# Kernel tuning notes

Measured on AMD Instinct MI355X. Metric: run time of the kernel, lower is better.

Reference implementation:

```python
"""Hybrid bidirectional encoder block (1 layer): parallel head groups (Hymba-style) of a
bidirectional Mamba-2 SSD mixer and a multi-scale PoolFormer-style pooling mixer. Both read the
same RMS-normalised input through ONE combined input projection and share ONE output projection.
This is followed by a gated conv-MLP channel mixer. Sandwich RMSNorm wraps every sub-layer, and a
Gemma-3n-style per-layer input embedding is added last.

Inputs:  x (BATCH, SEQ, D_MODEL) float32, p (DEPTH, BATCH, SEQ, 256) float32, plus per-layer
         parameters stacked along a leading DEPTH axis.
Output:  (BATCH, SEQ, D_MODEL)
"""
import jax, jax.numpy as jnp
from jax import lax
import numpy as np

D_MODEL = 2048
BATCH = 1
SEQ = 8192
DEPTH = 1

D_MIX = D_MODEL
D_SSD = D_MIX // 2
SSD_HEAD_DIM = 64
SSD_HEADS = D_SSD // SSD_HEAD_DIM
SSD_GROUPS = 2
SSD_HEADS_PER_GROUP = SSD_HEADS // SSD_GROUPS
SSD_STATE = 128
SSD_CONV = 5
SSD_CHUNK = 128
SSD_CONV_DIM = D_SSD + 2 * SSD_GROUPS * SSD_STATE
D_POOL = D_MIX - D_SSD
POOL_WINDOWS = (2, 4, 8, 16)
POOL_GROUPS = len(POOL_WINDOWS)
POOL_GROUP_DIM = D_POOL // POOL_GROUPS
D_IN_PROJ = D_SSD + SSD_CONV_DIM + 2 * SSD_HEADS + D_POOL
D_FF = 5632
FFN_CONV = 3
D_PLE = 256
EPS = 1e-6


F32 = jnp.float32


def rmsnorm(x, g):
    xf = x.astype(F32)
    y = xf * lax.rsqrt(jnp.mean(xf * xf, axis=-1, keepdims=True) + EPS)
    return (y * g.astype(F32)).astype(x.dtype)


def dwconv_centred(u, w, bias):
    """Depthwise centred conv over positions. u (b,L,C), w (K,C) with K odd, bias (C,)."""
    k = w.shape[0]
    L = u.shape[1]
    half = k // 2
    up = jnp.pad(u, ((0, 0), (half, half), (0, 0)))
    wf = w.astype(u.dtype)
    y = up[:, 0:L] * wf[0]
    for j in range(1, k):
        y = y + up[:, j:j + L] * wf[j]
    return y + bias.astype(u.dtype)


def ssd_scan(xs, dt, a, bm, cm):
    """Chunked Mamba-2 SSD scan (one direction, left-to-right).
    xs (b,L,g,e,p), dt (b,L,g,e) > 0, a (g,e) < 0, bm/cm (b,L,g,n). Returns (b,L,g,e,p) f32."""
    b, L, g, e, pdim = xs.shape
    n = bm.shape[-1]
    c = L // SSD_CHUNK
    q = SSD_CHUNK
    xdt = (xs.astype(F32) * dt[..., None]).reshape(b, c, q, g, e, pdim)
    da = jnp.moveaxis((dt * a).reshape(b, c, q, g, e), 2, -1)
    acum = jnp.cumsum(da, axis=-1)
    bmc = bm.astype(F32).reshape(b, c, q, g, n)
    cmc = cm.astype(F32).reshape(b, c, q, g, n)
    causal = jnp.tril(jnp.ones((q, q), dtype=bool))
    seg = acum[..., :, None] - acum[..., None, :]
    decay = jnp.exp(jnp.where(causal, seg, -jnp.inf))
    cb = jnp.einsum("bclgn,bcsgn->bcgls", cmc, bmc)
    y_diag = jnp.einsum("bcgls,bcgels,bcsgep->bclgep", cb, decay, xdt)
    decay_to_end = jnp.exp(acum[..., -1:] - acum)
    states = jnp.einsum("bclgn,bcgel,bclgep->bcgepn", bmc, decay_to_end, xdt)
    chunk_decay = jnp.exp(acum[..., -1])

    def step(h, inp):
        s, d = inp
        return h * d[..., None, None] + s, h

    h0 = jnp.zeros((b, g, e, pdim, n), F32)
    _, h_in = lax.scan(step, h0, (jnp.moveaxis(states, 1, 0), jnp.moveaxis(chunk_decay, 1, 0)))
    h_in = jnp.moveaxis(h_in, 0, 1)
    y_off = jnp.einsum("bclgn,bcgepn,bcgel->bclgep", cmc, h_in, jnp.exp(acum))
    return (y_diag + y_off).reshape(b, L, g, e, pdim)


def ssd_mixer(z, xbc, dt_raw, conv_w, conv_b, dt_bias, a_log, d_skip, norm_w):
    """Bidirectional Mamba-2 SSD head group. z (b,L,D_SSD), xbc (b,L,SSD_CONV_DIM), dt_raw (b,L,2H)."""
    b, L, _ = z.shape
    G, E = SSD_GROUPS, SSD_HEADS_PER_GROUP
    xbc = jax.nn.silu(dwconv_centred(xbc, conv_w, conv_b))
    xs, bm, cm = jnp.split(xbc, [D_SSD, D_SSD + G * SSD_STATE], axis=-1)
    xs = xs.reshape(b, L, G, E, SSD_HEAD_DIM)
    bm = bm.reshape(b, L, G, SSD_STATE)
    cm = cm.reshape(b, L, G, SSD_STATE)
    dt = jax.nn.softplus(dt_raw.astype(F32).reshape(b, L, 2, SSD_HEADS) + dt_bias.astype(F32))
    dt = dt.reshape(b, L, 2, G, E)
    a = (-jnp.exp(a_log.astype(F32))).reshape(2, G, E)
    flip = lambda t: jnp.flip(t, axis=1)
    y_fwd = ssd_scan(xs, dt[:, :, 0], a[0], bm, cm)
    y_bwd = flip(ssd_scan(flip(xs), flip(dt[:, :, 1]), a[1], flip(bm), flip(cm)))
    y = y_fwd + y_bwd + xs.astype(F32) * d_skip.astype(F32).reshape(G, E)[:, :, None]
    y = y.reshape(b, L, D_SSD) * jax.nn.silu(z.astype(F32))
    y = y.reshape(b, L, G, D_SSD // G)
    y = y * lax.rsqrt(jnp.mean(y * y, axis=-1, keepdims=True) + EPS)
    return (y.reshape(b, L, D_SSD) * norm_w.astype(F32)).astype(z.dtype)


def pool_mixer(u, w, scale):
    """Multi-scale centred mean pooling minus identity, per-group linear map, per-channel scale.
    u (b,L,D_POOL), w (POOL_GROUPS, cg, cg), scale (D_POOL,)."""
    b, L, _ = u.shape
    uf = u.astype(F32).reshape(b, L, POOL_GROUPS, POOL_GROUP_DIM)
    cs = jnp.concatenate([jnp.zeros((b, 1, POOL_GROUPS, POOL_GROUP_DIM), F32),
                          jnp.cumsum(uf, axis=1)], axis=1)
    t = jnp.arange(L)
    means = []
    for gi, k in enumerate(POOL_WINDOWS):
        lo = jnp.clip(t - k // 2, 0, L)
        hi = jnp.clip(t + (k - k // 2), 0, L)
        csg = cs[:, :, gi]
        cnt = (hi - lo).astype(F32)[None, :, None]
        means.append((csg[:, hi] - csg[:, lo]) / cnt)
    mixed = jnp.stack(means, axis=2) - uf
    y = jnp.einsum("blgc,gcd->blgd", mixed, w.astype(F32))
    return (y.reshape(b, L, D_POOL) * scale.astype(F32)).astype(u.dtype)


def conv_glu(hn, w_up, conv_w, conv_b, w_down):
    up = hn @ w_up
    gate, val = jnp.split(up, 2, axis=-1)
    gate = dwconv_centred(gate, conv_w, conv_b)
    return (jax.nn.gelu(gate, approximate=True) * val) @ w_down


def setup_inputs(seed: int = 0) -> dict:
    key = jax.random.key(seed)
    ks = jax.random.split(key, 24)
    nrm = lambda k, shape, s: jax.random.normal(k, shape, F32) * s
    gain = lambda k: 1.0 + 0.02 * jax.random.normal(k, (DEPTH, D_MODEL), F32)
    dt0 = jnp.exp(jax.random.uniform(ks[6], (DEPTH, 2, SSD_HEADS), F32,
                                     np.log(1e-3).astype(np.float32), np.log(1e-1).astype(np.float32)))
    dt_bias = dt0 + jnp.log(-jnp.expm1(-dt0))
    return {
        "x": jax.random.normal(ks[0], (BATCH, SEQ, D_MODEL), F32),
        "p": jax.random.normal(ks[1], (DEPTH, BATCH, SEQ, D_PLE), F32),
        "mix_norm_pre": gain(ks[2]),
        "mix_norm_post": gain(ks[3]),
        "w_in": nrm(ks[4], (DEPTH, D_MODEL, D_IN_PROJ), D_MODEL ** -0.5),
        "ssd_conv_w": nrm(ks[5], (DEPTH, SSD_CONV, SSD_CONV_DIM), SSD_CONV ** -0.5),
        "ssd_conv_b": nrm(ks[7], (DEPTH, SSD_CONV_DIM), 0.02),
        "ssd_dt_bias": dt_bias,
        "ssd_a_log": jnp.log(jax.random.uniform(ks[8], (DEPTH, 2, SSD_HEADS), F32, 1.0, 16.0)),
        "ssd_d": 1.0 + 0.1 * jax.random.normal(ks[9], (DEPTH, SSD_HEADS), F32),
        "ssd_norm": 1.0 + 0.02 * jax.random.normal(ks[10], (DEPTH, D_SSD), F32),
        "pool_w": nrm(ks[11], (DEPTH, POOL_GROUPS, POOL_GROUP_DIM, POOL_GROUP_DIM), POOL_GROUP_DIM ** -0.5),
        "pool_scale": 1.0 + 0.1 * jax.random.normal(ks[12], (DEPTH, D_POOL), F32),
        "w_out": nrm(ks[13], (DEPTH, D_MIX, D_MODEL), D_MIX ** -0.5),
        "ffn_norm_pre": gain(ks[14]),
        "ffn_norm_post": gain(ks[15]),
        "w_ffn_up": nrm(ks[16], (DEPTH, D_MODEL, 2 * D_FF), D_MODEL ** -0.5),
        "ffn_conv_w": nrm(ks[17], (DEPTH, FFN_CONV, D_FF), FFN_CONV ** -0.5),
        "ffn_conv_b": nrm(ks[18], (DEPTH, D_FF), 0.02),
        "w_ffn_down": nrm(ks[19], (DEPTH, D_FF, D_MODEL), D_FF ** -0.5),
        "ple_norm_pre": gain(ks[20]),
        "w_ple_gate": nrm(ks[21], (DEPTH, D_MODEL, D_MODEL), D_MODEL ** -0.5),
        "w_ple": nrm(ks[22], (DEPTH, D_PLE, D_MODEL), D_PLE ** -0.5),
        "ple_norm_post": gain(ks[23]),
    }


def reference(x, p, mix_norm_pre, mix_norm_post, w_in, ssd_conv_w, ssd_conv_b, ssd_dt_bias,
              ssd_a_log, ssd_d, ssd_norm, pool_w, pool_scale, w_out, ffn_norm_pre, ffn_norm_post,
              w_ffn_up, ffn_conv_w, ffn_conv_b, w_ffn_down, ple_norm_pre, w_ple_gate, w_ple,
              ple_norm_post):
    h = x
    split_at = [D_SSD, D_SSD + SSD_CONV_DIM, D_SSD + SSD_CONV_DIM + 2 * SSD_HEADS]
    for i in range(DEPTH):
        hn = rmsnorm(h, mix_norm_pre[i])
        proj = hn @ w_in[i]
        z, xbc, dt_raw, u = jnp.split(proj, split_at, axis=-1)
        y_ssd = ssd_mixer(z, xbc, dt_raw, ssd_conv_w[i], ssd_conv_b[i], ssd_dt_bias[i],
                          ssd_a_log[i], ssd_d[i], ssd_norm[i])
        y_pool = pool_mixer(u, pool_w[i], pool_scale[i])
        mix = jnp.concatenate([y_ssd, y_pool], axis=-1) @ w_out[i]
        h = h + rmsnorm(mix, mix_norm_post[i])
        hn = rmsnorm(h, ffn_norm_pre[i])
        ff = conv_glu(hn, w_ffn_up[i], ffn_conv_w[i], ffn_conv_b[i], w_ffn_down[i])
        h = h + rmsnorm(ff, ffn_norm_post[i])
        gate = jax.nn.sigmoid(rmsnorm(h, ple_norm_pre[i]) @ w_ple_gate[i])
        h = h + rmsnorm(gate * (p[i] @ w_ple[i]), ple_norm_post[i])
    return h
```

## Files before the change

kernel.hip:

```cpp
#include <hip/hip_runtime.h>
#include <hip/hip_cooperative_groups.h>
#include <cstdio>
#include <cstdint>
namespace cg = cooperative_groups;

namespace pg8 {
#define PG8_LAS __attribute__((address_space(3)))
typedef unsigned short bf16_t;
typedef short bf16x8 __attribute__((ext_vector_type(8)));
typedef float f32x4 __attribute__((ext_vector_type(4)));
typedef unsigned u32x4 __attribute__((ext_vector_type(4)));
typedef unsigned u32x2 __attribute__((ext_vector_type(2)));
constexpr int BM = 256, BK = 64, HALF = 128, HTB = HALF * BK * 2  , STAGE_BYTES = 8 * HTB, NXCD = 8, WGM = 8;

__host__ __device__ __forceinline__ int lds_byte(int r, int c) { const int st = (r >> 4) * 2 + (c >> 5), rr = r & 15, cc = c & 31, ob = rr * 64 + cc * 2; return st * 1024 + (ob ^ (((ob >> 9) & 1) << 5)); }
__host__ __device__ __forceinline__ void stage_rc(int b, int& R, int& C) { const int st = b / 1024, sb = b % 1024, swz = sb ^ (((sb >> 9) & 1) << 5); R = (st >> 1) * 16 + swz / 64; C = (st & 1) * 32 + (swz % 64) / 2; }
__host__ __device__ __forceinline__ int perm32(int rho) { const int n = rho >> 4, i = rho & 15; return 8 * (i >> 2) + 4 * n + (i & 3); }

struct Unit { int pm, pn; };
struct Gemm { const bf16_t* A; const bf16_t* Bt; int lda, ldb, K, a_pn_off;
    __device__ __forceinline__ const char* a_ptr(const Unit& u) const { return (const char*)(A + (size_t)u.pm * BM * lda + (size_t)u.pn * a_pn_off); }
    __device__ __forceinline__ const char* b_ptr(const Unit& u) const { return (const char*)(Bt + (size_t)u.pn * BM * ldb); }
};

// ... 225 lines not shown
        if (!has_next) break;
#pragma unroll
        for (int a = 0; a < 2; ++a)
#pragma unroll
            for (int b = 0; b < 2; ++b)
#pragma unroll
                for (int m = 0; m < 4; ++m)
#pragma unroll
                    for (int n = 0; n < 2; ++n) acc[a][b][m][n] = (f32x4){0.f, 0.f, 0.f, 0.f};
        cur = nxt; cA = nA; cB = nB; ++ui;
        if constexpr (ALIGN_EPI) { if (wr == 1) PG8_BAR; }
    }
    PG8_WAIT_V(0);
    if constexpr (!ALIGN_EPI) { if (wr == 0) PG8_BAR; }
    PG8_BAR;
    if constexpr (Epi::AFTER_DRAIN) { E.fused(acc, cur, wr, wc, fr, fq, lds, wid, lane); S.done(cur); }
#undef PG8_SA
#undef PG8_SB
#undef PG8_STAGE
#undef PG8_LDA
#undef PG8_LDB
#undef PG8_MMA
#undef PG8_WAIT_V
#undef PG8_WAIT_L
#undef PG8_BAR
#undef PG8_SCHED
}
}

constexpr int NWAVES = 8;
constexpr int L = 8192, DM = 2048, DSSD = 1024, NH = 16, NCH = 64  , DFF = 5632, DPLE = 256;
constexpr int NPROJ = 3584;
constexpr int NPROJ_PAD = 3840;
constexpr float EPS = 1e-6f;
#ifndef MK_N_LAUNCHES
#define MK_N_LAUNCHES 1
#endif
constexpr int N_PHASES = 14;
#ifndef DUP_MASK
#define DUP_MASK 0u
#endif

constexpr size_t MiB = 1u << 20;
constexpr size_t WS_WDOWN = 1 * MiB, WS_WUP = 23 * MiB, WS_HN = 67 * MiB, WS_PP = 99 * MiB, WS_WGATE = 131 * MiB, WS_WPLE = 139 * MiB, WS_WPOOL = 140 * MiB;
constexpr size_t WS_UP = 141 * MiB;
constexpr size_t WS_WIN = 141 * MiB, WS_WOUT = 156 * MiB, WS_PROJ = 164 * MiB, WS_YCAT = 224 * MiB, WS_MIXED = 256 * MiB, WS_XST = 272 * MiB;
constexpr size_t WS_BM = 288 * MiB, WS_BMT = 292 * MiB, WS_CM = 296 * MiB, WS_TAB = 300 * MiB, WS_DTRAW = 302 * MiB, WS_HIN = 304 * MiB, WS_PBF = 336 * MiB;
constexpr size_t WS_STATES = 67 * MiB;
constexpr size_t WS_MIX = 256 * MiB;
constexpr size_t WS_FF = 23 * MiB;
constexpr size_t WS_ACT = 141 * MiB;
constexpr size_t WS_EDGE = 229 * MiB;
constexpr size_t WS_HN3 = 234 * MiB, WS_T = 266 * MiB;
constexpr size_t WS_END = 340 * MiB;

constexpr int LDS_BYTES = 155648;
constexpr int LDS_XCH = 131072, LDS_MISC = 155648 - 256;
constexpr int CW_BAR = 4096;
constexpr size_t CTL_ZERO_BYTES = 65536;

#define LAS __attribute__((address_space(3)))
typedef unsigned short bf16;
typedef unsigned v4u __attribute__((ext_vector_type(4)));
typedef unsigned v2u __attribute__((ext_vector_type(2)));
typedef float f32x4 __attribute__((ext_vector_type(4)));
typedef float f32x2 __attribute__((ext_vector_type(2)));
typedef short bf16x8 __attribute__((ext_vector_type(8)));
#define LDS_WAIT() asm volatile("s_waitcnt lgkmcnt(0)" ::: "memory")
__device__ __forceinline__ unsigned f2bf(float f) { unsigned u = __builtin_bit_cast(unsigned, f); return (u + 0x7fffu + ((u >> 16) & 1u)) >> 16; }
__device__ __forceinline__ unsigned pk2(float lo, float hi) { return f2bf(lo) | (f2bf(hi) << 16); }
__device__ __forceinline__ float bf2f(bf16 b) { return __uint_as_float((unsigned)b << 16); }
__device__ __forceinline__ float bflo(unsigned u) { return __uint_as_float(u << 16); }
__device__ __forceinline__ float bfhi(unsigned u) { return __uint_as_float(u & 0xffff0000u); }
__device__ __forceinline__ float wave_sum(float v) {
#pragma unroll
    for (int o = 1; o < 64; o <<= 1) v += __shfl_xor(v, o);
    return v;
}
__device__ __forceinline__ float dot4(f32x4 a) { return (a.x * a.x + a.y * a.y) + (a.z * a.z + a.w * a.w); }

#define XB_TMO      128
#define XB_XCNT(j)  (256  + 64 * (j))
#define XB_XSUB(j)  (1280 + 64 * (j))
#define XB_XGEN(j)  (2304 + 64 * (j))
#define XB_TOP      3328
#define XB_TOPGEN   3392
#define XCD_BAR_WORDS 3456
#define XB_SPIN_CAP (1u << 18)

__device__ __forceinline__ unsigned xb_ld(unsigned* p)              { return __hip_atomic_load(p, __ATOMIC_RELAXED, __HIP_MEMORY_SCOPE_AGENT); }
__device__ __forceinline__ unsigned xb_add(unsigned* p, unsigned v) { return __hip_atomic_fetch_add(p, v, __ATOMIC_RELAXED, __HIP_MEMORY_SCOPE_AGENT); }
__device__ __forceinline__ unsigned xb_xcc_id() { return (unsigned)__builtin_amdgcn_s_getreg((3 << 11) | 20) & 0xFu; }
#define XB_SPIN(cond, bar) do { unsigned _sp = 0; while (cond) { __builtin_amdgcn_s_sleep(1); \
    if ((++_sp & 255u) == 0u) { if (xb_ld(&(bar)[XB_TMO])) break; if (_sp > XB_SPIN_CAP) { atomicAdd(&(bar)[XB_TMO], 1u); break; } } } } while (0)

struct XcdBarrier {
    unsigned* bar; unsigned x;
    volatile LAS unsigned* st;
};

__device__ __forceinline__ XcdBarrier xcd_barrier_post(unsigned* bar, volatile LAS unsigned* st) {
    XcdBarrier b; b.bar = bar; b.x = xb_xcc_id(); b.st = st;
    if (threadIdx.x == 0) (void)xb_add(&bar[XB_XCNT(b.x)], 1u);
    return b;
}
__device__ __forceinline__ void xcd_barrier_complete(unsigned* bar, unsigned x, unsigned& nloc, unsigned& nx) {
    const unsigned G = gridDim.x * gridDim.y * gridDim.z;
    unsigned sum, cnt, mine, sp = 0u;
    for (;;) {
        sum = 0u; cnt = 0u; mine = 0u;
#pragma unroll
        for (unsigned j = 0; j < 16; ++j) { const unsigned c = xb_ld(&bar[XB_XCNT(j)]); sum += c; cnt += (c > 0u) ? 1u : 0u; mine = (j == x) ? c : mine; }
        if (sum == G) break;
        __builtin_amdgcn_s_sleep(1);
        if ((++sp & 255u) == 0u) { if (xb_ld(&bar[XB_TMO])) break; if (sp > XB_SPIN_CAP) { atomicAdd(&bar[XB_TMO], 1u); break; } }
    }
    nloc = mine > 0u ? mine : 1u; nx = cnt > 0u ? cnt : 1u;
}

__device__ __forceinline__ void xcd_barrier(const XcdBarrier& b) {
    asm volatile("s_waitcnt vmcnt(0)" ::: "memory");
    __syncthreads();
    if (threadIdx.x == 0) {
        unsigned* bar = b.bar;
        __builtin_amdgcn_s_waitcnt(0);
        unsigned nloc = b.st[0], nx = b.st[1];
        if (nloc == 0u) { xcd_barrier_complete(bar, b.x, nloc, nx); b.st[0] = nloc; b.st[1] = nx; }
        const unsigned old = xb_add(&bar[XB_XSUB(b.x)], 1u);
        const unsigned gen = old / nloc;
        if (old + 1u == (gen + 1u) * nloc) {
            __builtin_amdgcn_fence(__ATOMIC_RELEASE, "agent");
            asm volatile("s_waitcnt vmcnt(0)" ::: "memory");
            const unsigned og = xb_add(&bar[XB_TOP], 1u);
            const unsigned tg = og / nx;
            if (og + 1u == (tg + 1u) * nx) xb_add(&bar[XB_TOPGEN], 1u);
            else XB_SPIN(xb_ld(&bar[XB_TOPGEN]) == tg, bar);
            __builtin_amdgcn_fence(__ATOMIC_ACQUIRE, "agent");
            xb_add(&bar[XB_XGEN(b.x)], 1u);
            asm volatile("s_waitcnt vmcnt(0)" ::: "memory");
        } else {
            XB_SPIN(xb_ld(&bar[XB_XGEN(b.x)]) == gen, bar);
            __builtin_amdgcn_fence(__ATOMIC_ACQUIRE, "agent");
            asm volatile("s_waitcnt vmcnt(0)" ::: "memory");
        }
    }
    __syncthreads();
}

struct Ptrs {
    const float *x, *p, *mix_norm_pre, *mix_norm_post, *w_in, *ssd_conv_w, *ssd_conv_b, *ssd_dt_bias, *ssd_a_log, *ssd_d, *ssd_norm, *pool_w, *pool_scale, *w_out,
        *ffn_norm_pre, *ffn_norm_post, *w_ffn_up, *ffn_conv_w, *ffn_conv_b, *w_ffn_down, *ple_norm_pre, *w_ple_gate, *w_ple, *ple_norm_post;
    float* out; unsigned char* ws;
};

__device__ __forceinline__ void p0_transpose_item(const float* W, int N, bf16* WT, int ldt, int drow0, int k0, int n0, const float* scale, LAS float* scr, int lane) {
#pragma unroll 8
    for (int i = 0; i < 32; ++i) { const int kk = 2 * i + (lane >> 5); scr[kk * 33 + (lane & 31)] = W[(size_t)(k0 + kk) * N + n0 + (lane & 31)]; }
    LDS_WAIT(); asm volatile("" ::: "memory");
    const int c = lane & 7;
#pragma unroll
    for (int j = 0; j < 4; ++j) { const int n = (lane >> 3) + 8 * j; const LAS float* s = scr + (8 * c) * 33 + n; const float sc = scale ? scale[n0 + n] : 1.f;
        v4u o; o.x = pk2(s[0 * 33] * sc, s[1 * 33] * sc); o.y = pk2(s[2 * 33] * sc, s[3 * 33] * sc); o.z = pk2(s[4 * 33] * sc, s[5 * 33] * sc); o.w = pk2(s[6 * 33] * sc, s[7 * 33] * sc);
        *(v4u*)(WT + (size_t)(drow0 + n) * ldt + k0 + 8 * c) = o; }
    LDS_WAIT(); asm volatile("" ::: "memory");
}
__device__ __forceinline__ void rms_row_to_bf16(const float* xrow, const float* g, bf16* orow, int lane) {
    const f32x4* xr = (const f32x4*)xrow + lane; f32x4 v[8]; float s = 0.f;
#pragma unroll
    for (int j = 0; j < 8; ++j) { v[j] = xr[64 * j]; s += dot4(v[j]); }
    const float r = 1.f / sqrtf(wave_sum(s) * (1.f / DM) + EPS);
#pragma unroll
    for (int j = 0; j < 8; ++j) { const f32x4 gv = ((const f32x4*)g)[lane + 64 * j]; const f32x4 o = v[j] * r * gv;
        *(v2u*)(orow + (size_t)(lane + 64 * j) * 4) = (v2u){pk2(o.x, o.y), pk2(o.z, o.w)}; }
}
__device__ __forceinline__ void p0_prologue(const Ptrs& P, LAS unsigned char* lds, int G, int wave, int lane) {
    LAS float* scr = (LAS float*)(lds + wave * 16384);
    const int gw = blockIdx.x * NWAVES + wave, NGW = G * NWAVES;
    bf16* w_inT = (bf16*)(P.ws + WS_WIN); bf16* w_outT = (bf16*)(P.ws + WS_WOUT); bf16* w_upT = (bf16*)(P.ws + WS_WUP); bf16* w_downT = (bf16*)(P.ws + WS_WDOWN);
    bf16* w_gateT = (bf16*)(P.ws + WS_WGATE); bf16* w_pleT = (bf16*)(P.ws + WS_WPLE); bf16* w_poolT = (bf16*)(P.ws + WS_WPOOL);
    constexpr int I_IN = 32 * 113, I_OUT = 32 * 64, I_UP = 32 * 352, I_DOWN = 88 * 64, I_GATE = 32 * 64, I_PLE = 4 * 64, I_POOL = 4 * 32;
    constexpr int NITEMS = I_IN + I_OUT + I_UP + I_DOWN + I_GATE + I_PLE + I_POOL;
    for (int it = gw; it < NITEMS; it += NGW) {
        int r = it;
        if (r < I_IN) { const int kb = r / 113, nb = r % 113; const int drow = nb < 80 ? nb * 32 : (nb == 80 ? 3584 : (nb - 1) * 32);
            p0_transpose_item(P.w_in, 3616, w_inT, DM, drow, kb * 64, nb * 32, nullptr, scr, lane); continue; } r -= I_IN;
        if (r < I_OUT) { const int kb = r / 64, nb = r % 64; p0_transpose_item(P.w_out, DM, w_outT, DM, nb * 32, kb * 64, nb * 32, nullptr, scr, lane); continue; } r -= I_OUT;
        if (r < I_UP) { const int kb = r / 352, nb = r % 352; const int isv = nb >= 176, c0 = (nb - isv * 176) * 32; const int drow = (c0 >> 7) * 256 + isv * 128 + (c0 & 127);
            p0_transpose_item(P.w_ffn_up, 2 * DFF, w_upT, DM, drow, kb * 64, nb * 32, nullptr, scr, lane); continue; } r -= I_UP;
        if (r < I_DOWN) { const int kb = r / 64, nb = r % 64; p0_transpose_item(P.w_ffn_down, DM, w_downT, DFF, nb * 32, kb * 64, nb * 32, nullptr, scr, lane); continue; } r -= I_DOWN;
        if (r < I_GATE) { const int kb = r / 64, nb = r % 64; p0_transpose_item(P.w_ple_gate, DM, w_gateT, DM, nb * 32, kb * 64, nb * 32, nullptr, scr, lane); continue; } r -= I_GATE;
        if (r < I_PLE) { const int kb = r / 64, nb = r % 64; p0_transpose_item(P.w_ple, DM, w_pleT, DPLE, nb * 32, kb * 64, nb * 32, nullptr, scr, lane); continue; } r -= I_PLE;
        { const int gi = r / 32, q = r % 32, kb = q / 8, nb = q % 8;
          p0_transpose_item(P.pool_w + (size_t)gi * 65536, 256, w_poolT + (size_t)gi * 65536, 256, nb * 32, kb * 64, nb * 32, P.pool_scale + gi * 256, scr, lane); }
    }
    { v4u* zp = (v4u*)(w_inT + (size_t)3616 * DM); const int nz = 224 * DM * 2 / 16;
      for (int i = gw * 64 + lane; i < nz; i += NGW * 64) zp[i] = (v4u){0u, 0u, 0u, 0u}; }
    { const f32x4* ps = (const f32x4*)P.p; v2u* pd = (v2u*)(P.ws + WS_PBF); const int np = L * DPLE / 4;
      for (int i = gw * 64 + lane; i < np; i += NGW * 64) { const f32x4 v = ps[i]; pd[i] = (v2u){pk2(v.x, v.y), pk2(v.z, v.w)}; } }
    bf16* hn = (bf16*)(P.ws + WS_HN);
    for (int m = gw; m < L; m += NGW) rms_row_to_bf16(P.x + (size_t)m * DM, P.mix_norm_pre, hn + (size_t)m * DM, lane);
}

__device__ __forceinline__ float softplus_f(float x) { return fmaxf(x, 0.f) + log1pf(__expf(-fabsf(x))); }
template <int K> __device__ __forceinline__ void pool_item(const bf16* src, bf16* dst, int t0) {
    constexpr int H = K / 2, NR = 8 + K - 1;
    float v[NR];
#pragma unroll
    for (int r = 0; r < NR; ++r) { const int t = t0 - H + r; v[r] = (t >= 0 && t < L) ? bf2f(src[(size_t)t * NPROJ]) : 0.f; }
#pragma unroll
    for (int i = 0; i < 8; ++i) { const int t = t0 + i; const int lo = t - H > 0 ? t - H : 0, hi = t + H < L ? t + H : L; float s = 0.f;
#pragma unroll
        for (int r = 0; r < K; ++r) s += v[i + r];
        const float o = s / (float)(hi - lo) - v[i + H]; dst[(size_t)t * 1024] = (bf16)f2bf(o); }
}
__device__ __forceinline__ void p2_phase(const Ptrs& P, int G, int wave, int lane) {
    const int gw = blockIdx.x * NWAVES + wave, NGW = G * NWAVES;
    const bf16* proj = (const bf16*)(P.ws + WS_PROJ); const float* dtraw = (const float*)(P.ws + WS_DTRAW); float* tab = (float*)(P.ws + WS_TAB);
    bf16* xsT = (bf16*)(P.ws + WS_XST); bf16* Bm = (bf16*)(P.ws + WS_BM); bf16* BmT = (bf16*)(P.ws + WS_BMT); bf16* Cm = (bf16*)(P.ws + WS_CM); bf16* mixed = (bf16*)(P.ws + WS_MIXED);
    for (int id = gw; id < NCH * 2 * NH; id += NGW) {
        const int c = id >> 5, dir = (id >> 4) & 1, h = id & 15;
        const float bias = P.ssd_dt_bias[dir * NH + h], a = -__expf(P.ssd_a_log[dir * NH + h]);
        const int i0 = 2 * lane, i1 = 2 * lane + 1, l0 = dir ? 127 - i0 : i0, l1 = dir ? 127 - i1 : i1;
        const float dt0 = softplus_f(dtraw[(size_t)(c * 128 + l0) * 32 + dir * NH + h] + bias), dt1 = softplus_f(dtraw[(size_t)(c * 128 + l1) * 32 + dir * NH + h] + bias);
        const float da0 = dt0 * a, da1 = dt1 * a; float s = da0 + da1;
#pragma unroll
        for (int o = 1; o < 64; o <<= 1) { const float t = __shfl_up(s, o); if (lane >= o) s += t; }
        const float excl = s - (da0 + da1);
        float* ta = tab + ((size_t)(dir * NCH + c) * NH + h) * 128; float* td = tab + ((size_t)((2 + dir) * NCH + c) * NH + h) * 128;
        ta[l0] = excl + da0; ta[l1] = s; td[l0] = dt0; td[l1] = dt1;
    }
    for (int it = gw; it < 1024 * 24; it += NGW) {
        const int tb = it / 24, cb = it % 24, t0 = tb * 8, ch = cb * 64 + lane;
        const bf16* src = proj + 1024 + ch; float v[12];
#pragma unroll
        for (int r = 0; r < 12; ++r) { const int t = t0 - 2 + r; v[r] = (t >= 0 && t < L) ? bf2f(src[(size_t)t * NPROJ]) : 0.f; }
        float w[5];
#pragma unroll
        for (int j = 0; j < 5; ++j) w[j] = P.ssd_conv_w[j * 1536 + ch];
        const float b = P.ssd_conv_b[ch]; float o[8];
#pragma unroll
        for (int i = 0; i < 8; ++i) { float a = b;
#pragma unroll
            for (int j = 0; j < 5; ++j) a += w[j] * v[i + j];
            o[i] = a / (1.f + __expf(-a)); }
        const v4u pk = (v4u){pk2(o[0], o[1]), pk2(o[2], o[3]), pk2(o[4], o[5]), pk2(o[6], o[7])};
        const int c = t0 >> 7, l0 = t0 & 127;
        if (cb < 16) {
            *(v4u*)(xsT + ((size_t)((c * NH + cb) * 64 + lane)) * 128 + l0) = pk;
        } else if (cb < 20) {
            const int gn = ch - 1024, g = gn >> 7, n = gn & 127;
            *(v4u*)(BmT + ((size_t)((c * 2 + g) * 128 + n)) * 128 + l0) = pk;
#pragma unroll
            for (int i = 0; i < 8; ++i) Bm[(size_t)(t0 + i) * 256 + gn] = (bf16)f2bf(o[i]);
        } else {
            const int cn = ch - 1280;
#pragma unroll
            for (int i = 0; i < 8; ++i) Cm[(size_t)(t0 + i) * 256 + cn] = (bf16)f2bf(o[i]);
        }
    }
    for (int it = gw; it < 1024 * 16; it += NGW) {
        const int tb = it >> 4, cb = it & 15, t0 = tb * 8, ch = cb * 64 + lane, gi = cb >> 2;
        const bf16* src = proj + 2560 + ch; bf16* dst = mixed + ch;
        if (gi == 0) pool_item<2>(src, dst, t0); else if (gi == 1) pool_item<4>(src, dst, t0); else if (gi == 2) pool_item<8>(src, dst, t0); else pool_item<16>(src, dst, t0);
    }
}

__device__ __forceinline__ void p3_phase(const Ptrs& P, int G, int wave, int lane) {
    const int gw = blockIdx.x * NWAVES + wave, NGW = G * NWAVES, fr = lane & 15, fq = lane >> 4;
    const float* tab = (const float*)(P.ws + WS_TAB); const bf16* xsT = (const bf16*)(P.ws + WS_XST); const bf16* BmT = (const bf16*)(P.ws + WS_BMT); float* states = (float*)(P.ws + WS_STATES);
    for (int id = gw; id < NCH * 2 * NH; id += NGW) {
        const int c = id >> 5, dir = (id >> 4) & 1, h = id & 15, g = h >> 3;
        const float* ta = tab + ((size_t)(dir * NCH + c) * NH + h) * 128; const float* td = tab + ((size_t)((2 + dir) * NCH + c) * NH + h) * 128;
        const float a_end = dir ? ta[0] : ta[127];
        f32x4 acc[4][8];
#pragma unroll
        for (int mt = 0; mt < 4; ++mt)
#pragma unroll
            for (int nt = 0; nt < 8; ++nt) acc[mt][nt] = (f32x4){0.f, 0.f, 0.f, 0.f};
#pragma unroll 1
        for (int kk = 0; kk < 4; ++kk) {
            const int lb = kk * 32 + fq * 8;
            const f32x4 a0 = *(const f32x4*)(ta + lb), a1 = *(const f32x4*)(ta + lb + 4), d0 = *(const f32x4*)(td + lb), d1 = *(const f32x4*)(td + lb + 4);
            float w[8];
#pragma unroll
            for (int i = 0; i < 4; ++i) { w[i] = d0[i] * __expf(a_end - a0[i]); w[4 + i] = d1[i] * __expf(a_end - a1[i]); }
            bf16x8 Af[4];
#pragma unroll
            for (int mt = 0; mt < 4; ++mt) { const v4u raw = *(const v4u*)(xsT + ((size_t)((c * NH + h) * 64 + mt * 16 + fr)) * 128 + lb);
                v4u sc; sc.x = pk2(bflo(raw.x) * w[0], bfhi(raw.x) * w[1]); sc.y = pk2(bflo(raw.y) * w[2], bfhi(raw.y) * w[3]);
                sc.z = pk2(bflo(raw.z) * w[4], bfhi(raw.z) * w[5]); sc.w = pk2(bflo(raw.w) * w[6], bfhi(raw.w) * w[7]);
                Af[mt] = __builtin_bit_cast(bf16x8, sc); }
#pragma unroll
            for (int nt = 0; nt < 8; ++nt) { const bf16x8 Bf = *(const bf16x8*)(BmT + ((size_t)((c * 2 + g) * 128 + nt * 16 + fr)) * 128 + lb);
#pragma unroll
                for (int mt = 0; mt < 4; ++mt) acc[mt][nt] = __builtin_amdgcn_mfma_f32_16x16x32_bf16(Bf, Af[mt], acc[mt][nt], 0, 0, 0); }
        }
        float* so = states + ((size_t)((dir * NCH + c) * NH + h)) * 64 * 128;
#pragma unroll
        for (int mt = 0; mt < 4; ++mt)
#pragma unroll
            for (int nt = 0; nt < 8; ++nt) *(f32x4*)(so + (size_t)(mt * 16 + fr) * 128 + nt * 16 + fq * 4) = acc[mt][nt];
    }
}

__device__ __forceinline__ void p4_phase(const Ptrs& P, int G) {
    const float* tab = (const float*)(P.ws + WS_TAB); const float* states = (const float*)(P.ws + WS_STATES); bf16* hin = (bf16*)(P.ws + WS_HIN);
    for (int e = blockIdx.x * 512 + threadIdx.x; e < 2 * NH * 64 * 64; e += G * 512) {
        const int n2 = e & 63, p = (e >> 6) & 63, h = (e >> 12) & 15, dir = e >> 16;
        const size_t eo = (size_t)p * 128 + 2 * n2, cstride = (size_t)NH * 64 * 128;
        const float* sb = states + ((size_t)(dir * NCH) * NH + h) * 64 * 128 + eo; bf16* hb = hin + ((size_t)(dir * NCH) * NH + h) * 64 * 128 + eo;
        const float* ta = tab + ((size_t)(dir * NCH) * NH + h) * 128 + (dir ? 0 : 127);
        f32x2 st = (f32x2){0.f, 0.f};
#pragma unroll 1
        for (int i0 = 0; i0 < NCH; i0 += 8) {
            f32x2 sv[8]; float cd[8];
#pragma unroll
            for (int j = 0; j < 8; ++j) { const int c = dir ? NCH - 1 - (i0 + j) : i0 + j; sv[j] = *(const f32x2*)(sb + (size_t)c * cstride); cd[j] = ta[(size_t)c * NH * 128]; }
#pragma unroll
            for (int j = 0; j < 8; ++j) { const int c = dir ? NCH - 1 - (i0 + j) : i0 + j;
                *(unsigned*)(hb + (size_t)c * cstride) = pk2(st.x, st.y);
                const float d = __expf(cd[j]); st = st * d + sv[j]; }
        }
    }
}

constexpr int P5_PITCH = 272, P5_MAT = 64 * P5_PITCH, P5_STAGE = 16384, P5_Q = P5_STAGE + 6 * P5_MAT;
__device__ __forceinline__ void p5_ssd_unit(const Ptrs& P, LAS unsigned char* lds, int c, int g, int rh, int tid, int wave, int lane) {
    const int fr = lane & 15, fq = lane >> 4, rt = wave & 3, hs = wave >> 2, grt = rh * 4 + rt;
    const float* tab = (const float*)(P.ws + WS_TAB); const bf16* xsT = (const bf16*)(P.ws + WS_XST); const bf16* Bm = (const bf16*)(P.ws + WS_BM); const bf16* Cm = (const bf16*)(P.ws + WS_CM);
    const bf16* hin = (const bf16*)(P.ws + WS_HIN); const bf16* proj = (const bf16*)(P.ws + WS_PROJ); bf16* ycat = (bf16*)(P.ws + WS_YCAT);
    LAS float* T = (LAS float*)lds;
    LAS unsigned char* SB = lds + P5_STAGE;
    LAS float* Q = (LAS float*)(lds + P5_Q);
    const int t0 = c * 128, lrow = 64 * rh + 16 * rt + fr;
    const int srow0 = tid >> 4, scol = tid & 15;
    v4u R[12];
#define P5_LOAD(i) do { _Pragma("unroll") for (int k = 0; k < 12; ++k) { const int mi = k >> 1, hsel = mi / 3, mat = mi % 3, row = srow0 + 32 * (k & 1), h = g * 8 + hsel * 4 + (i); \
        const bf16* src = (mat == 0) ? xsT + ((size_t)(c * NH + h) * 64 + row) * 128 : hin + ((size_t)(((mat - 1) * NCH + c) * NH + h) * 64 + row) * 128; \
        R[k] = *(const v4u*)(src + scol * 8); } } while (0)
#define P5_STORE() do { _Pragma("unroll") for (int k = 0; k < 12; ++k) { const int mi = k >> 1, row = srow0 + 32 * (k & 1); *(LAS v4u*)(SB + mi * P5_MAT + row * P5_PITCH + scol * 16) = R[k]; } } while (0)
    __syncthreads();
    for (int idx = tid; idx < 4 * 8 * 128; idx += 512) { const int which = idx >> 10, hh = (idx >> 7) & 7, l = idx & 127; T[idx] = tab[((size_t)(which * NCH + c) * NH + g * 8 + hh) * 128 + l]; }
    bf16x8 Cf[4];
#pragma unroll
    for (int kk = 0; kk < 4; ++kk) Cf[kk] = *(const bf16x8*)(Cm + (size_t)(t0 + lrow) * 256 + g * 128 + kk * 32 + fq * 8);
    f32x4 cb[8];
#pragma unroll
    for (int st = 0; st < 8; ++st) { cb[st] = (f32x4){0.f, 0.f, 0.f, 0.f};
#pragma unroll
        for (int kk = 0; kk < 4; ++kk) { const bf16x8 Bf = *(const bf16x8*)(Bm + (size_t)(t0 + st * 16 + fr) * 256 + g * 128 + kk * 32 + fq * 8);
            cb[st] = __builtin_amdgcn_mfma_f32_16x16x32_bf16(Bf, Cf[kk], cb[st], 0, 0, 0); } }
    float sumsq = 0.f;
    bf16* yrow = ycat + (size_t)(t0 + lrow) * DM + g * 512 + hs * 256 + fq * 4;
#pragma unroll 1
// ... 89 lines not shown
    const int gw = blockIdx.x * NWAVES + wave, NGW = G * NWAVES;
    bf16* up = (bf16*)(P.ws + WS_UP);
    for (int it = gw; it < 1024 * 11; it += NGW) {
        const int tb = it / 11, cb = it % 11, t0 = tb * 8, ch = cb * 512 + lane * 8;
        float w0[8], w1[8], w2[8], bb[8];
#pragma unroll
        for (int q = 0; q < 2; ++q) { const f32x4 a = *(const f32x4*)(P.ffn_conv_w + ch + 4 * q), b = *(const f32x4*)(P.ffn_conv_w + DFF + ch + 4 * q), c = *(const f32x4*)(P.ffn_conv_w + 2 * DFF + ch + 4 * q), d = *(const f32x4*)(P.ffn_conv_b + ch + 4 * q);
#pragma unroll
            for (int e = 0; e < 4; ++e) { w0[4 * q + e] = a[e]; w1[4 * q + e] = b[e]; w2[4 * q + e] = c[e]; bb[4 * q + e] = d[e]; } }
        v4u prev, cur, nxt;
        prev = (t0 > 0) ? *(const v4u*)(up + (size_t)(t0 - 1) * (2 * DFF) + ch) : (v4u){0u, 0u, 0u, 0u};
        cur = *(const v4u*)(up + (size_t)t0 * (2 * DFF) + ch);
#pragma unroll
        for (int i = 0; i < 8; ++i) { const int t = t0 + i;
            nxt = (t + 1 < L) ? *(const v4u*)(up + (size_t)(t + 1) * (2 * DFF) + ch) : (v4u){0u, 0u, 0u, 0u};
            const v4u vv = *(const v4u*)(up + (size_t)t * (2 * DFF) + DFF + ch);
            const unsigned pw[4] = {prev.x, prev.y, prev.z, prev.w}, cw[4] = {cur.x, cur.y, cur.z, cur.w}, nw[4] = {nxt.x, nxt.y, nxt.z, nxt.w}, vw[4] = {vv.x, vv.y, vv.z, vv.w}; unsigned ow[4];
#pragma unroll
            for (int q = 0; q < 4; ++q) {
                const float g0 = bb[2 * q] + w0[2 * q] * bflo(pw[q]) + w1[2 * q] * bflo(cw[q]) + w2[2 * q] * bflo(nw[q]);
                const float g1 = bb[2 * q + 1] + w0[2 * q + 1] * bfhi(pw[q]) + w1[2 * q + 1] * bfhi(cw[q]) + w2[2 * q + 1] * bfhi(nw[q]);
                ow[q] = pk2(gelu_tanh(g0) * bflo(vw[q]), gelu_tanh(g1) * bfhi(vw[q])); }
            *(v4u*)(up + (size_t)t * (2 * DFF) + DFF + ch) = (v4u){ow[0], ow[1], ow[2], ow[3]};
            prev = cur; cur = nxt; }
    }
}

struct Args { Ptrs P; int ph_lo, ph_hi, coop, pad; };
__global__ void __launch_bounds__(NWAVES * 64, 2) fwd_kernel(Args args) {
    extern __shared__ __attribute__((aligned(16))) unsigned char lds_raw[];
    LAS unsigned char* lds = (LAS unsigned char*)lds_raw;
    const Ptrs& P = args.P;
    const int G = gridDim.x;
#define PH_VARS int tid_ = threadIdx.x; asm volatile("" : "+v"(tid_)); const int tid = tid_, lane = tid & 63, wave = __builtin_amdgcn_readfirstlane(tid >> 6), gw = blockIdx.x * NWAVES + wave, NGW = G * NWAVES; (void)tid; (void)lane; (void)gw; (void)NGW;
    const int lo = args.ph_lo, hi = args.ph_hi;
#define IN(k) (lo <= (k) && (k) < hi)
    volatile LAS unsigned* MISC = (volatile LAS unsigned*)(lds + LDS_MISC);
    if (threadIdx.x < 32) MISC[threadIdx.x] = 0u;
    __syncthreads();
    XcdBarrier bar; bar.bar = (unsigned*)P.ws + CW_BAR; bar.x = 0; bar.st = nullptr;
    if (args.coop) bar = xcd_barrier_post((unsigned*)P.ws + CW_BAR, MISC + 8);
    if (args.coop == 2) cg::this_grid().sync();
#define SEAM(k) do { if (IN(k) && IN((k) + 1)) { xcd_barrier(bar); } } while (0)
    unsigned char* ws = P.ws;
#define HN ((bf16*)(ws + WS_HN))

    if (IN(0)) { PH_VARS p0_prologue(P, lds, G, wave, lane); } SEAM(0);
    if (IN(1)) {
        pg8::Gemm g{HN, (const bf16*)(ws + WS_WIN), DM, DM, DM, 0}; pg8::StaticOrder S; S.init(L, NPROJ_PAD, G, (int)blockIdx.x);
        pg8::EpiProj E{(bf16*)(ws + WS_PROJ), (float*)(ws + WS_DTRAW)};
        pg8::gemm_phase<pg8::EpiProj, pg8::StaticOrder, true, true>(lds, g, S, E);
    } SEAM(1);
    if (IN(2)) { PH_VARS p2_phase(P, G, wave, lane); } SEAM(2);
    if (IN(3)) { PH_VARS p3_phase(P, G, wave, lane); } SEAM(3);
    if (IN(4)) { p4_phase(P, G); } SEAM(4);
    if (IN(5)) { PH_VARS
        for (int u = blockIdx.x; u < NCH * 4; u += G) p5_ssd_unit(P, lds, u >> 2, (u >> 1) & 1, u & 1, tid, wave, lane);
        __syncthreads();
        int k256 = 256; asm volatile("" : "+s"(k256));
        {
            pg8::Gemm g{(const bf16*)(ws + WS_MIXED), (const bf16*)(ws + WS_WPOOL), 1024, 256, k256, 256}; pg8::StaticOrder S; S.init(L, 1024, G, (int)blockIdx.x);
            pg8::EpiBf16 E{(bf16*)(ws + WS_YCAT) + 1024, DM};
            pg8::gemm_phase<pg8::EpiBf16, pg8::StaticOrder, true, true>(lds, g, S, E);
        }
        {
            pg8::Gemm g{(const bf16*)(ws + WS_PBF), (const bf16*)(ws + WS_WPLE), DPLE, DPLE, k256, 0}; pg8::StaticOrder S; S.init(L, DM, G, (int)blockIdx.x);
            pg8::EpiBf16 E{(bf16*)(ws + WS_PP), DM};
            pg8::gemm_phase<pg8::EpiBf16, pg8::StaticOrder, true, true>(lds, g, S, E);
        }
    } SEAM(5);
    if (IN(6)) {
        pg8::Gemm g{(const bf16*)(ws + WS_YCAT), (const bf16*)(ws + WS_WOUT), DM, DM, DM, 0}; pg8::StaticOrder S; S.init(L, DM, G, (int)blockIdx.x);
        pg8::EpiF32 E{(float*)(ws + WS_MIX), DM};
        pg8::gemm_phase<pg8::EpiF32, pg8::StaticOrder, true, true>(lds, g, S, E);
    } SEAM(6);
    if (IN(7)) { PH_VARS
        for (int m = gw; m < L; m += NGW) res_norm_norm_row((const float*)(ws + WS_MIX) + (size_t)m * DM, P.x + (size_t)m * DM, P.out + (size_t)m * DM, P.mix_norm_post, P.ffn_norm_pre, HN + (size_t)m * DM, lane);
    } SEAM(7);
    if (IN(8)) {
        pg8::Gemm g{HN, (const bf16*)(ws + WS_WUP), DM, DM, DM, 0}; pg8::StaticOrder S; S.init(L, 2 * DFF, G, (int)blockIdx.x);
        pg8::EpiGlu E{(bf16*)(ws + WS_ACT), (float*)(ws + WS_EDGE), P.ffn_conv_w, P.ffn_conv_b, lds + LDS_XCH};
        pg8::gemm_phase<pg8::EpiGlu, pg8::StaticOrder, true, true>(lds, g, S, E);
    } SEAM(8);
    if (IN(10)) { PH_VARS
        pg8::Gemm g{(const bf16*)(ws + WS_ACT), (const bf16*)(ws + WS_WDOWN), DFF, DFF, DFF, 0}; pg8::StaticOrder S; S.init(L, DM, G, (int)blockIdx.x);
        { pg8::Unit u0; if (S.next(0, u0)) { const int pm = u0.pm; const float* E = (const float*)(ws + WS_EDGE); bf16* act = (bf16*)(ws + WS_ACT); const float* Ec = E + (size_t)pm * 6 * DFF;
            for (int idx = tid; idx < 2 * DFF; idx += NWAVES * 64) { const int which = idx >= DFF, ch = idx - which * DFF; float prev, cur, next, val; int row;
                if (!which) { prev = pm > 0 ? E[((size_t)(pm - 1) * 6 + 3) * DFF + ch] : 0.f; cur = Ec[0 * DFF + ch]; next = Ec[1 * DFF + ch]; val = Ec[4 * DFF + ch]; row = 256 * pm; }
                else { prev = Ec[2 * DFF + ch]; cur = Ec[3 * DFF + ch]; next = pm < 31 ? E[((size_t)(pm + 1) * 6 + 0) * DFF + ch] : 0.f; val = Ec[5 * DFF + ch]; row = 256 * pm + 255; }
                const float a = P.ffn_conv_b[ch] + P.ffn_conv_w[ch] * prev + P.ffn_conv_w[DFF + ch] * cur + P.ffn_conv_w[2 * DFF + ch] * next;
                act[(size_t)row * DFF + ch] = (bf16)f2bf(pg8::gelu_tanh_f(a) * val); } }
          __builtin_amdgcn_fence(__ATOMIC_SEQ_CST, "agent"); __syncthreads(); }
        pg8::EpiF32 E{(float*)(ws + WS_FF), DM};
        pg8::gemm_phase<pg8::EpiF32, pg8::StaticOrder, true, true>(lds, g, S, E);
    } SEAM(10);
    if (IN(11)) { PH_VARS
        bf16* hn3 = (bf16*)(ws + WS_HN3);
        for (int m = gw; m < L; m += NGW) res_norm_norm_row((const float*)(ws + WS_FF) + (size_t)m * DM, P.out + (size_t)m * DM, P.out + (size_t)m * DM, P.ffn_norm_post, P.ple_norm_pre, hn3 + (size_t)m * DM, lane);
    } SEAM(11);
    if (IN(12)) {
        pg8::Gemm g{(const bf16*)(ws + WS_HN3), (const bf16*)(ws + WS_WGATE), DM, DM, DM, 0}; pg8::StaticOrder S; S.init(L, DM, G, (int)blockIdx.x);
        pg8::EpiGate E{(float*)(ws + WS_T), (const bf16*)(ws + WS_PP), DM};
        pg8::gemm_phase<pg8::EpiGate, pg8::StaticOrder, true, true>(lds, g, S, E);
    } SEAM(12);
    if (IN(13)) { PH_VARS
        for (int m = gw; m < L; m += NGW) res_norm_row((const float*)(ws + WS_T) + (size_t)m * DM, P.out + (size_t)m * DM, P.out + (size_t)m * DM, P.ple_norm_post, lane);
    }
// ... 32 lines not shown
```

Baseline: 1.280 ms.

## Restructure SSD chunk-state phase with LDS-shared B and vectorise conv/pool passes

The chunk-state phase is rebuilt as per-block units in which all eight heads of a group share one copy of the B-matrix tile staged in LDS, instead of each wave reloading it from global memory. The per-position decay weights are now computed once in the scan-table pass and stored in a new workspace table. The depthwise conv and pooling passes process eight channels per lane with 16-byte loads and stores instead of scalar bf16 accesses, and the weight-transpose prologue batches its global loads. These changes aim to cut redundant global traffic and memory instruction count, at the cost of higher register pressure and an extra LDS sync per unit.

```diff
diff --git a/kernel.hip b/kernel.hip
--- a/kernel.hip
+++ b/kernel.hip
@@ -301,7 +301,8 @@
 constexpr size_t WS_ACT = 141 * MiB;
 constexpr size_t WS_EDGE = 229 * MiB;
 constexpr size_t WS_HN3 = 234 * MiB, WS_T = 266 * MiB;
-constexpr size_t WS_END = 340 * MiB;
+constexpr size_t WS_TABW = 340 * MiB;
+constexpr size_t WS_END = 341 * MiB;
 
 constexpr int LDS_BYTES = 155648;
 constexpr int LDS_XCH = 131072, LDS_MISC = 155648 - 256;
@@ -403,8 +404,11 @@
 };
 
 __device__ __forceinline__ void p0_transpose_item(const float* W, int N, bf16* WT, int ldt, int drow0, int k0, int n0, const float* scale, LAS float* scr, int lane) {
-#pragma unroll 8
-    for (int i = 0; i < 32; ++i) { const int kk = 2 * i + (lane >> 5); scr[kk * 33 + (lane & 31)] = W[(size_t)(k0 + kk) * N + n0 + (lane & 31)]; }
+    float ld[32];
+#pragma unroll
+    for (int i = 0; i < 32; ++i) { const int kk = 2 * i + (lane >> 5); ld[i] = W[(size_t)(k0 + kk) * N + n0 + (lane & 31)]; }
+#pragma unroll
+    for (int i = 0; i < 32; ++i) { const int kk = 2 * i + (lane >> 5); scr[kk * 33 + (lane & 31)] = ld[i]; }
     LDS_WAIT(); asm volatile("" ::: "memory");
     const int c = lane & 7;
 #pragma unroll
@@ -451,20 +455,30 @@
 }
 
 __device__ __forceinline__ float softplus_f(float x) { return fmaxf(x, 0.f) + log1pf(__expf(-fabsf(x))); }
-template <int K> __device__ __forceinline__ void pool_item(const bf16* src, bf16* dst, int t0) {
+template <int K> __device__ __forceinline__ void pool_item(const bf16* src  , bf16* dst  , int t0) {
     constexpr int H = K / 2, NR = 8 + K - 1;
-    float v[NR];
-#pragma unroll
-    for (int r = 0; r < NR; ++r) { const int t = t0 - H + r; v[r] = (t >= 0 && t < L) ? bf2f(src[(size_t)t * NPROJ]) : 0.f; }
-#pragma unroll
-    for (int i = 0; i < 8; ++i) { const int t = t0 + i; const int lo = t - H > 0 ? t - H : 0, hi = t + H < L ? t + H : L; float s = 0.f;
-#pragma unroll
-        for (int r = 0; r < K; ++r) s += v[i + r];
-        const float o = s / (float)(hi - lo) - v[i + H]; dst[(size_t)t * 1024] = (bf16)f2bf(o); }
+    v4u rows[NR];
+#pragma unroll
+    for (int r = 0; r < NR; ++r) { const int t = t0 - H + r; rows[r] = (t >= 0 && t < L) ? *(const v4u*)(src + (size_t)t * NPROJ) : (v4u){0u, 0u, 0u, 0u}; }
+    float inv[8];
+#pragma unroll
+    for (int i = 0; i < 8; ++i) { const int t = t0 + i; const int lo = t - H > 0 ? t - H : 0, hi = t + H < L ? t + H : L; inv[i] = 1.f / (float)(hi - lo); }
+    unsigned ow[8][4];
+#pragma unroll
+    for (int w = 0; w < 4; ++w) { float vl[NR], vh[NR];
+#pragma unroll
+        for (int r = 0; r < NR; ++r) { const unsigned u = rows[r][w]; vl[r] = bflo(u); vh[r] = bfhi(u); }
+#pragma unroll
+        for (int i = 0; i < 8; ++i) { float sl = 0.f, sh = 0.f;
+#pragma unroll
+            for (int r = 0; r < K; ++r) { sl += vl[i + r]; sh += vh[i + r]; }
+            ow[i][w] = pk2(sl * inv[i] - vl[i + H], sh * inv[i] - vh[i + H]); } }
+#pragma unroll
+    for (int i = 0; i < 8; ++i) *(v4u*)(dst + (size_t)(t0 + i) * 1024) = (v4u){ow[i][0], ow[i][1], ow[i][2], ow[i][3]};
 }
 __device__ __forceinline__ void p2_phase(const Ptrs& P, int G, int wave, int lane) {
     const int gw = blockIdx.x * NWAVES + wave, NGW = G * NWAVES;
-    const bf16* proj = (const bf16*)(P.ws + WS_PROJ); const float* dtraw = (const float*)(P.ws + WS_DTRAW); float* tab = (float*)(P.ws + WS_TAB);
+    const bf16* proj = (const bf16*)(P.ws + WS_PROJ); const float* dtraw = (const float*)(P.ws + WS_DTRAW); float* tab = (float*)(P.ws + WS_TAB); float* tabw = (float*)(P.ws + WS_TABW);
     bf16* xsT = (bf16*)(P.ws + WS_XST); bf16* Bm = (bf16*)(P.ws + WS_BM); bf16* BmT = (bf16*)(P.ws + WS_BMT); bf16* Cm = (bf16*)(P.ws + WS_CM); bf16* mixed = (bf16*)(P.ws + WS_MIXED);
     for (int id = gw; id < NCH * 2 * NH; id += NGW) {
         const int c = id >> 5, dir = (id >> 4) & 1, h = id & 15;
@@ -477,78 +491,89 @@
         const float excl = s - (da0 + da1);
         float* ta = tab + ((size_t)(dir * NCH + c) * NH + h) * 128; float* td = tab + ((size_t)((2 + dir) * NCH + c) * NH + h) * 128;
         ta[l0] = excl + da0; ta[l1] = s; td[l0] = dt0; td[l1] = dt1;
-    }
-    for (int it = gw; it < 1024 * 24; it += NGW) {
-        const int tb = it / 24, cb = it % 24, t0 = tb * 8, ch = cb * 64 + lane;
-        const bf16* src = proj + 1024 + ch; float v[12];
-#pragma unroll
-        for (int r = 0; r < 12; ++r) { const int t = t0 - 2 + r; v[r] = (t >= 0 && t < L) ? bf2f(src[(size_t)t * NPROJ]) : 0.f; }
-        float w[5];
-#pragma unroll
-        for (int j = 0; j < 5; ++j) w[j] = P.ssd_conv_w[j * 1536 + ch];
-        const float b = P.ssd_conv_b[ch]; float o[8];
-#pragma unroll
-        for (int i = 0; i < 8; ++i) { float a = b;
-#pragma unroll
-            for (int j = 0; j < 5; ++j) a += w[j] * v[i + j];
-            o[i] = a / (1.f + __expf(-a)); }
-        const v4u pk = (v4u){pk2(o[0], o[1]), pk2(o[2], o[3]), pk2(o[4], o[5]), pk2(o[6], o[7])};
+        const float tot = __shfl(s, 63); float* tw = tabw + ((size_t)(dir * NCH + c) * NH + h) * 128;
+        tw[l0] = dt0 * __expf(tot - (excl + da0)); tw[l1] = dt1 * __expf(tot - s);
+    }
+    for (int it = gw; it < 1024 * 3; it += NGW) {
+        const int tb = it / 3, cs = it % 3, t0 = tb * 8, ch = cs * 512 + lane * 8;
+        const bf16* src = proj + 1024 + ch; v4u rows[12];
+#pragma unroll
+        for (int r = 0; r < 12; ++r) { const int t = t0 - 2 + r; rows[r] = (t >= 0 && t < L) ? *(const v4u*)(src + (size_t)t * NPROJ) : (v4u){0u, 0u, 0u, 0u}; }
+        unsigned oc[8][4], ot[8][4];
+#pragma unroll
+        for (int w = 0; w < 4; ++w) {
+            float wl[5], wh[5];
+#pragma unroll
+            for (int j = 0; j < 5; ++j) { const f32x2 wv = *(const f32x2*)(P.ssd_conv_w + j * 1536 + ch + 2 * w); wl[j] = wv.x; wh[j] = wv.y; }
+            const f32x2 bv = *(const f32x2*)(P.ssd_conv_b + ch + 2 * w);
+            float vl[12], vh[12], fl[8], fh[8];
+#pragma unroll
+            for (int r = 0; r < 12; ++r) { const unsigned u = rows[r][w]; vl[r] = bflo(u); vh[r] = bfhi(u); }
+#pragma unroll
+            for (int i = 0; i < 8; ++i) { float al = bv.x, ah = bv.y;
+#pragma unroll
+                for (int j = 0; j < 5; ++j) { al += wl[j] * vl[i + j]; ah += wh[j] * vh[i + j]; }
+                fl[i] = al / (1.f + __expf(-al)); fh[i] = ah / (1.f + __expf(-ah)); ot[i][w] = pk2(fl[i], fh[i]); }
+#pragma unroll
+            for (int q = 0; q < 4; ++q) { oc[2 * w][q] = pk2(fl[2 * q], fl[2 * q + 1]); oc[2 * w + 1][q] = pk2(fh[2 * q], fh[2 * q + 1]); }
+        }
         const int c = t0 >> 7, l0 = t0 & 127;
-        if (cb < 16) {
-            *(v4u*)(xsT + ((size_t)((c * NH + cb) * 64 + lane)) * 128 + l0) = pk;
-        } else if (cb < 20) {
-            const int gn = ch - 1024, g = gn >> 7, n = gn & 127;
-            *(v4u*)(BmT + ((size_t)((c * 2 + g) * 128 + n)) * 128 + l0) = pk;
-#pragma unroll
-            for (int i = 0; i < 8; ++i) Bm[(size_t)(t0 + i) * 256 + gn] = (bf16)f2bf(o[i]);
+        if (cs < 2) {
+#pragma unroll
+            for (int e = 0; e < 8; ++e) { const int che = ch + e; *(v4u*)(xsT + ((size_t)((c * NH + (che >> 6)) * 64 + (che & 63))) * 128 + l0) = (v4u){oc[e][0], oc[e][1], oc[e][2], oc[e][3]}; }
+        } else if (lane < 32) {
+            const int gn0 = lane * 8;
+#pragma unroll
+            for (int e = 0; e < 8; ++e) { const int gn = gn0 + e; *(v4u*)(BmT + ((size_t)((c * 2 + (gn >> 7)) * 128 + (gn & 127))) * 128 + l0) = (v4u){oc[e][0], oc[e][1], oc[e][2], oc[e][3]}; }
+#pragma unroll
+            for (int i = 0; i < 8; ++i) *(v4u*)(Bm + (size_t)(t0 + i) * 256 + gn0) = (v4u){ot[i][0], ot[i][1], ot[i][2], ot[i][3]};
         } else {
-            const int cn = ch - 1280;
-#pragma unroll
-            for (int i = 0; i < 8; ++i) Cm[(size_t)(t0 + i) * 256 + cn] = (bf16)f2bf(o[i]);
+            const int cn0 = (lane - 32) * 8;
+#pragma unroll
+            for (int i = 0; i < 8; ++i) *(v4u*)(Cm + (size_t)(t0 + i) * 256 + cn0) = (v4u){ot[i][0], ot[i][1], ot[i][2], ot[i][3]};
         }
     }
-    for (int it = gw; it < 1024 * 16; it += NGW) {
-        const int tb = it >> 4, cb = it & 15, t0 = tb * 8, ch = cb * 64 + lane, gi = cb >> 2;
+    for (int it = gw; it < 512 * 4; it += NGW) {
+        const int tb = it >> 2, gi = it & 3, t0 = tb * 16 + (lane >> 5) * 8, ch = gi * 256 + (lane & 31) * 8;
         const bf16* src = proj + 2560 + ch; bf16* dst = mixed + ch;
         if (gi == 0) pool_item<2>(src, dst, t0); else if (gi == 1) pool_item<4>(src, dst, t0); else if (gi == 2) pool_item<8>(src, dst, t0); else pool_item<16>(src, dst, t0);
     }
 }
 
-__device__ __forceinline__ void p3_phase(const Ptrs& P, int G, int wave, int lane) {
-    const int gw = blockIdx.x * NWAVES + wave, NGW = G * NWAVES, fr = lane & 15, fq = lane >> 4;
-    const float* tab = (const float*)(P.ws + WS_TAB); const bf16* xsT = (const bf16*)(P.ws + WS_XST); const bf16* BmT = (const bf16*)(P.ws + WS_BMT); float* states = (float*)(P.ws + WS_STATES);
-    for (int id = gw; id < NCH * 2 * NH; id += NGW) {
-        const int c = id >> 5, dir = (id >> 4) & 1, h = id & 15, g = h >> 3;
-        const float* ta = tab + ((size_t)(dir * NCH + c) * NH + h) * 128; const float* td = tab + ((size_t)((2 + dir) * NCH + c) * NH + h) * 128;
-        const float a_end = dir ? ta[0] : ta[127];
-        f32x4 acc[4][8];
+__device__ __forceinline__ void p3_unit(const Ptrs& P, LAS unsigned char* lds, int c, int g, int dir, int tid, int wave, int lane) {
+    const int fr = lane & 15, fq = lane >> 4, h = g * 8 + wave;
+    const float* tw = (const float*)(P.ws + WS_TABW) + ((size_t)(dir * NCH + c) * NH + h) * 128;
+    const bf16* xh = (const bf16*)(P.ws + WS_XST) + ((size_t)(c * NH + h) * 64) * 128; const bf16* bt = (const bf16*)(P.ws + WS_BMT) + ((size_t)(c * 2 + g) * 128) * 128;
+    float* so = (float*)(P.ws + WS_STATES) + ((size_t)((dir * NCH + c) * NH + h)) * 64 * 128;
+    __syncthreads();
+#pragma unroll
+    for (int k = 0; k < 4; ++k) { const int q = tid + 512 * k, row = q >> 4, c16 = q & 15; *(LAS v4u*)(lds + row * 272 + c16 * 16) = *(const v4u*)(bt + (size_t)row * 128 + c16 * 8); }
+    bf16x8 Af[4][4];
+#pragma unroll
+    for (int kk = 0; kk < 4; ++kk) { const int lb = kk * 32 + fq * 8; const f32x4 w0 = *(const f32x4*)(tw + lb), w1 = *(const f32x4*)(tw + lb + 4);
+#pragma unroll
+        for (int mt = 0; mt < 4; ++mt) { const v4u raw = *(const v4u*)(xh + (size_t)(mt * 16 + fr) * 128 + lb);
+            v4u sc; sc.x = pk2(bflo(raw.x) * w0[0], bfhi(raw.x) * w0[1]); sc.y = pk2(bflo(raw.y) * w0[2], bfhi(raw.y) * w0[3]);
+            sc.z = pk2(bflo(raw.z) * w1[0], bfhi(raw.z) * w1[1]); sc.w = pk2(bflo(raw.w) * w1[2], bfhi(raw.w) * w1[3]);
+            Af[kk][mt] = __builtin_bit_cast(bf16x8, sc); } }
+    __syncthreads();
+#pragma unroll
+    for (int nh = 0; nh < 2; ++nh) {
+        f32x4 acc[4][4];
 #pragma unroll
         for (int mt = 0; mt < 4; ++mt)
 #pragma unroll
-            for (int nt = 0; nt < 8; ++nt) acc[mt][nt] = (f32x4){0.f, 0.f, 0.f, 0.f};
-#pragma unroll 1
-        for (int kk = 0; kk < 4; ++kk) {
-            const int lb = kk * 32 + fq * 8;
-            const f32x4 a0 = *(const f32x4*)(ta + lb), a1 = *(const f32x4*)(ta + lb + 4), d0 = *(const f32x4*)(td + lb), d1 = *(const f32x4*)(td + lb + 4);
-            float w[8];
-#pragma unroll
-            for (int i = 0; i < 4; ++i) { w[i] = d0[i] * __expf(a_end - a0[i]); w[4 + i] = d1[i] * __expf(a_end - a1[i]); }
-            bf16x8 Af[4];
-#pragma unroll
-            for (int mt = 0; mt < 4; ++mt) { const v4u raw = *(const v4u*)(xsT + ((size_t)((c * NH + h) * 64 + mt * 16 + fr)) * 128 + lb);
-                v4u sc; sc.x = pk2(bflo(raw.x) * w[0], bfhi(raw.x) * w[1]); sc.y = pk2(bflo(raw.y) * w[2], bfhi(raw.y) * w[3]);
-                sc.z = pk2(bflo(raw.z) * w[4], bfhi(raw.z) * w[5]); sc.w = pk2(bflo(raw.w) * w[6], bfhi(raw.w) * w[7]);
-                Af[mt] = __builtin_bit_cast(bf16x8, sc); }
-#pragma unroll
-            for (int nt = 0; nt < 8; ++nt) { const bf16x8 Bf = *(const bf16x8*)(BmT + ((size_t)((c * 2 + g) * 128 + nt * 16 + fr)) * 128 + lb);
-#pragma unroll
-                for (int mt = 0; mt < 4; ++mt) acc[mt][nt] = __builtin_amdgcn_mfma_f32_16x16x32_bf16(Bf, Af[mt], acc[mt][nt], 0, 0, 0); }
-        }
-        float* so = states + ((size_t)((dir * NCH + c) * NH + h)) * 64 * 128;
+            for (int nt = 0; nt < 4; ++nt) acc[mt][nt] = (f32x4){0.f, 0.f, 0.f, 0.f};
+#pragma unroll
+        for (int kk = 0; kk < 4; ++kk)
+#pragma unroll
+            for (int nt = 0; nt < 4; ++nt) { const bf16x8 Bf = *(const LAS bf16x8*)(lds + (nh * 64 + nt * 16 + fr) * 272 + (kk * 32 + fq * 8) * 2);
+#pragma unroll
+                for (int mt = 0; mt < 4; ++mt) acc[mt][nt] = __builtin_amdgcn_mfma_f32_16x16x32_bf16(Bf, Af[kk][mt], acc[mt][nt], 0, 0, 0); }
 #pragma unroll
         for (int mt = 0; mt < 4; ++mt)
 #pragma unroll
-            for (int nt = 0; nt < 8; ++nt) *(f32x4*)(so + (size_t)(mt * 16 + fr) * 128 + nt * 16 + fq * 4) = acc[mt][nt];
+            for (int nt = 0; nt < 4; ++nt) *(f32x4*)(so + (size_t)(mt * 16 + fr) * 128 + nh * 64 + nt * 16 + fq * 4) = acc[mt][nt];
     }
 }
 
@@ -744,7 +769,7 @@
         pg8::gemm_phase<pg8::EpiProj, pg8::StaticOrder, true, true>(lds, g, S, E);
     } SEAM(1);
     if (IN(2)) { PH_VARS p2_phase(P, G, wave, lane); } SEAM(2);
-    if (IN(3)) { PH_VARS p3_phase(P, G, wave, lane); } SEAM(3);
+    if (IN(3)) { PH_VARS for (int u = blockIdx.x; u < NCH * 4; u += G) p3_unit(P, lds, u >> 2, (u >> 1) & 1, u & 1, tid, wave, lane); } SEAM(3);
     if (IN(4)) { p4_phase(P, G); } SEAM(4);
     if (IN(5)) { PH_VARS
         for (int u = blockIdx.x; u < NCH * 4; u += G) p5_ssd_unit(P, lds, u >> 2, (u >> 1) & 1, u & 1, tid, wave, lane);
```

Result: faster. 1.216 ms (-5.0%).
